# Kernel optimization log

Hardware: AMD Instinct MI355X
Metric: run time of the kernel (lower is better)

## Reference

```python
import jax, jax.numpy as jnp
from jax import lax
import numpy as np

D_MODEL = 2048
BATCH = 4
SEQ = 8192
DEPTH = 4

GRID_W = 64
CTX_LEN = 256
HEAD_DIM = 128
ROPE_THETA = 10000.0

RET_HEADS = 4
RET_DIM = RET_HEADS * HEAD_DIM
RET_CHUNK = 128
SWA_HEADS = 6
SWA_KV_HEADS = 2
SWA_GROUP = SWA_HEADS // SWA_KV_HEADS
SWA_WINDOW = 128
SWA_BLOCK = 128
MLA_HEADS = 6
MLA_Q_RANK = 512
MLA_KV_RANK = 256
MLA_NOPE_DIM = 128
MLA_ROPE_DIM = 64
MLA_V_DIM = 128
MLA_Q_BLOCK = 128
MLA_SCALE = (MLA_NOPE_DIM + MLA_ROPE_DIM) ** -0.5

MIX_WIDTH = RET_DIM + SWA_HEADS * HEAD_DIM + MLA_HEADS * MLA_V_DIM
IN_SPLITS = (RET_DIM, RET_DIM, RET_DIM, RET_DIM,
             SWA_HEADS * HEAD_DIM, SWA_KV_HEADS * HEAD_DIM, SWA_KV_HEADS * HEAD_DIM,
             MLA_Q_RANK, MLA_KV_RANK, MLA_ROPE_DIM)
IN_WIDTH = 4 * RET_DIM + (SWA_HEADS + 2 * SWA_KV_HEADS) * HEAD_DIM + MLA_Q_RANK + MLA_KV_RANK + MLA_ROPE_DIM

D_FF = 5632
CONV_W = 3
N_MOD = 6
LN_EPS = 1e-5
RMS_EPS = 1e-6
NEG_INF = -1e30
DEEPNORM_ALPHA = (2 * DEPTH) ** 0.25
DEEPNORM_BETA = (8 * DEPTH) ** -0.25


def layer_norm(x, g, b):
    xf = x.astype(jnp.float32)
    mu = jnp.mean(xf, -1, keepdims=True)
    var = jnp.mean(jnp.square(xf - mu), -1, keepdims=True)
    return ((xf - mu) * lax.rsqrt(var + LN_EPS)).astype(x.dtype) * g + b


def rms_norm(x, g=None):
    xf = x.astype(jnp.float32)
    y = (xf * lax.rsqrt(jnp.mean(jnp.square(xf), -1, keepdims=True) + RMS_EPS)).astype(x.dtype)
    return y if g is None else y * g


def heads(t, n):
    return t.reshape(t.shape[:-1] + (n, t.shape[-1] // n))


def axial_rope_tables(n_tokens, dim):
    rows = n_tokens // GRID_W
    r, cc = jnp.meshgrid(jnp.arange(rows, dtype=jnp.float32), jnp.arange(GRID_W, dtype=jnp.float32), indexing="ij")
    r = r.reshape(-1)
    cc = cc.reshape(-1)
    n_freq = dim // 4
    inv = ROPE_THETA ** (-jnp.arange(n_freq, dtype=jnp.float32) / n_freq)
    ang_r = r[:, None] * inv
    ang_c = cc[:, None] * inv
    ang = jnp.concatenate([ang_r, ang_r, ang_c, ang_c], axis=-1)
    return jnp.cos(ang), jnp.sin(ang)


def apply_rope(x, cos, sin):
    nq = x.shape[-1] // 4
    xr = x.reshape(x.shape[:-1] + (2, 2, nq))
    rot = jnp.stack([-xr[..., 1, :], xr[..., 0, :]], axis=-2).reshape(x.shape)
    return x * cos[:, None, :].astype(x.dtype) + rot * sin[:, None, :].astype(x.dtype)


def retention_scan(q, k, v, log_gamma, state0):
    B, L, H, dk = q.shape
    dv = v.shape[-1]
    C = RET_CHUNK
    N = L // C
    dt = q.dtype
    qc = q.reshape(B, N, C, H, dk)
    kc = k.reshape(B, N, C, H, dk)
    vc = v.reshape(B, N, C, H, dv)
    pos = jnp.arange(C, dtype=jnp.float32)
    diff = pos[:, None] - pos[None, :]
    intra = jnp.where(diff >= 0, jnp.exp(log_gamma[:, None, None] * jnp.maximum(diff, 0.0)), 0.0).astype(dt)
    q_decay = jnp.exp(log_gamma[:, None] * (pos + 1.0)).astype(dt)
    k_decay = jnp.exp(log_gamma[:, None] * (C - 1.0 - pos)).astype(dt)
    chunk_decay = jnp.exp(log_gamma * C).astype(dt)[None, :, None, None]
    scores = jnp.einsum("bnihd,bnjhd->bnhij", qc, kc) * intra
    inner = jnp.einsum("bnhij,bnjhe->bnihe", scores, vc)
    kv = jnp.einsum("bnjhd,bnjhe,hj->nbhde", kc, vc, k_decay)

    def step(s, kv_n):
        return chunk_decay * s + kv_n, s

    s_final, s_in = lax.scan(step, state0, kv)
    cross = jnp.einsum("bnihd,nbhde,hi->bnihe", qc, s_in, q_decay)
    return (inner + cross).reshape(B, L, H, dv), s_final


def retention_bidir(q, k, v, lg_f, lg_b, s0_f, s0_b):
    out_f, s_f = retention_scan(q, k, v, lg_f, s0_f)
    out_b, s_b = retention_scan(q[:, ::-1], k[:, ::-1], v[:, ::-1], lg_b, s0_b)
    return out_f + out_b[:, ::-1], s_f, s_b


def softmax_with_sink(s, sink_kg):
    col = jnp.broadcast_to(sink_kg[:, :, None, None], s.shape[:-1] + (1,))
    p = jax.nn.softmax(jnp.concatenate([s, col], axis=-1), axis=-1)
    return p[..., :-1]


def swa_latent(q, k, v, k_ctx, v_ctx, sink_kg):
    B, L, H, d = q.shape
    Cb = SWA_BLOCK
    N = L // Cb
    qb = q.reshape(B, N, Cb, SWA_KV_HEADS, SWA_GROUP, d)

    def band(t):
        tp = jnp.pad(t, ((0, 0), (Cb, Cb), (0, 0), (0, 0))).reshape(B, N + 2, Cb, SWA_KV_HEADS, d)
        return jnp.concatenate([tp[:, :-2], tp[:, 1:-1], tp[:, 2:]], axis=2)

    kw, vw = band(k), band(v)
    scale = d ** -0.5
    s_loc = jnp.einsum("bnqkgd,bnskd->bnkgqs", qb, kw).astype(jnp.float32) * scale
    n_i = jnp.arange(N)[:, None, None]
    q_i = jnp.arange(Cb)[None, :, None]
    s_j = jnp.arange(3 * Cb)[None, None, :]
    key_pos = n_i * Cb + s_j - Cb
    valid = (jnp.abs(key_pos - (n_i * Cb + q_i)) <= SWA_WINDOW) & (key_pos >= 0) & (key_pos < L)
    s_loc = jnp.where(valid[None, :, None, None], s_loc, NEG_INF)
    s_ctx = jnp.einsum("bnqkgd,btkd->bnkgqt", qb, k_ctx).astype(jnp.float32) * scale
    p = softmax_with_sink(jnp.concatenate([s_loc, s_ctx], axis=-1), sink_kg).astype(v.dtype)
    out = (jnp.einsum("bnkgqs,bnskd->bnqkgd", p[..., :3 * Cb], vw)
           + jnp.einsum("bnkgqt,btkd->bnqkgd", p[..., 3 * Cb:], v_ctx))
    return out.reshape(B, L, H * d)


def swa_context(q, k, v, sink_kg):
    B, T, H, d = q.shape
    qg = q.reshape(B, T, SWA_KV_HEADS, SWA_GROUP, d)
    s = jnp.einsum("btkgd,bskd->bkgts", qg, k).astype(jnp.float32) * d ** -0.5
    p = softmax_with_sink(s, sink_kg).astype(v.dtype)
    return jnp.einsum("bkgts,bskd->btkgd", p, v).reshape(B, T, H * d)


def mla_project(cq, ckv, kr, q_norm, w_uq, kv_norm, w_ukv, cos, sin):
    B, L, _ = cq.shape
    q = (rms_norm(cq, q_norm) @ w_uq).reshape(B, L, MLA_HEADS, MLA_NOPE_DIM + MLA_ROPE_DIM)
    q_nope, q_rope = q[..., :MLA_NOPE_DIM], q[..., MLA_NOPE_DIM:]
    kv = (rms_norm(ckv, kv_norm) @ w_ukv).reshape(B, L, MLA_HEADS, MLA_NOPE_DIM + MLA_V_DIM)
    k_nope, v = kv[..., :MLA_NOPE_DIM], kv[..., MLA_NOPE_DIM:]
    k_rope = kr[:, :, None, :]
    if cos is not None:
        q_rope = apply_rope(q_rope, cos, sin)
        k_rope = apply_rope(k_rope, cos, sin)
    return q_nope, q_rope, k_nope, k_rope[:, :, 0], v


def mla_attend(q_nope, q_rope, k_nope, k_rope, v):
    s = (jnp.einsum("bqhd,bshd->bhqs", q_nope, k_nope)
         + jnp.einsum("bqhr,bsr->bhqs", q_rope, k_rope)).astype(jnp.float32) * MLA_SCALE
    p = jax.nn.softmax(s, axis=-1).astype(v.dtype)
    return jnp.einsum("bhqs,bshd->bqhd", p, v)


def mla_latent(qn, qr, kn, kr, v):
    B, L, H, _ = qn.shape
    N = L // MLA_Q_BLOCK

    def blocks(t):
        return jnp.moveaxis(t.reshape((B, N, MLA_Q_BLOCK) + t.shape[2:]), 1, 0)

    out = lax.map(lambda qs: mla_attend(qs[0], qs[1], kn, kr, v), (blocks(qn), blocks(qr)))
    return jnp.moveaxis(out, 0, 1).reshape(B, L, H * MLA_V_DIM)


def conv_ffn(h, w_up, conv_w, conv_b, w_down):
    L = h.shape[1]
    u, g = jnp.split(h @ w_up, 2, axis=-1)
    pad = CONV_W // 2
    gp = jnp.pad(g, ((0, 0), (pad, pad), (0, 0)))
    g = sum(gp[:, j:j + L] * conv_w[j] for j in range(CONV_W)) + conv_b
    return (jax.nn.silu(g) * u) @ w_down


def setup_inputs(seed: int = 0) -> dict:
    key = jax.random.key(seed)
    ks = jax.random.split(key, 24)
    f32 = jnp.float32

    def nrm(k, shape, scale):
        return jax.random.normal(k, shape, f32) * scale

    gam = 1.0 - 2.0 ** (-5.0 - np.arange(RET_HEADS))
    logit = jnp.asarray(np.log(gam / (1.0 - gam)), f32)
    return {
        "x": nrm(ks[0], (BATCH, SEQ, D_MODEL), 1.0),
        "c": nrm(ks[1], (BATCH, D_MODEL), 1.0),
        "ctx": nrm(ks[2], (BATCH, CTX_LEN, D_MODEL), 1.0),
        "c_ctx": nrm(ks[3], (D_MODEL,), 1.0),
        "ada_w": nrm(ks[4], (DEPTH, D_MODEL, N_MOD * D_MODEL), 0.5 * D_MODEL ** -0.5),
        "ada_b": nrm(ks[5], (DEPTH, N_MOD * D_MODEL), 0.02),
        "w_in": nrm(ks[6], (DEPTH, D_MODEL, IN_WIDTH), D_MODEL ** -0.5),
        "ret_decay_fwd": logit + nrm(ks[7], (DEPTH, RET_HEADS), 0.1),
        "ret_decay_bwd": logit + nrm(ks[8], (DEPTH, RET_HEADS), 0.1),
        "swa_sink": nrm(ks[9], (DEPTH, SWA_HEADS), 0.5),
        "mla_q_norm": 1.0 + nrm(ks[10], (DEPTH, MLA_Q_RANK), 0.02),
        "mla_w_uq": nrm(ks[11], (DEPTH, MLA_Q_RANK, MLA_HEADS * (MLA_NOPE_DIM + MLA_ROPE_DIM)), MLA_Q_RANK ** -0.5),
        "mla_kv_norm": 1.0 + nrm(ks[12], (DEPTH, MLA_KV_RANK), 0.02),
        "mla_w_ukv": nrm(ks[13], (DEPTH, MLA_KV_RANK, MLA_HEADS * (MLA_NOPE_DIM + MLA_V_DIM)), MLA_KV_RANK ** -0.5),
        "w_o": nrm(ks[14], (DEPTH, MIX_WIDTH, D_MODEL), DEEPNORM_BETA * MIX_WIDTH ** -0.5),
        "ln1_g": 1.0 + nrm(ks[15], (DEPTH, D_MODEL), 0.02),
        "ln1_b": nrm(ks[16], (DEPTH, D_MODEL), 0.02),
        "ffn_w_up": nrm(ks[17], (DEPTH, D_MODEL, 2 * D_FF), D_MODEL ** -0.5),
        "ffn_conv_w": nrm(ks[18], (DEPTH, CONV_W, D_FF), CONV_W ** -0.5),
        "ffn_conv_b": nrm(ks[19], (DEPTH, D_FF), 0.02),
        "ffn_w_down": nrm(ks[20], (DEPTH, D_FF, D_MODEL), DEEPNORM_BETA * D_FF ** -0.5),
        "ln2_g": 1.0 + nrm(ks[21], (DEPTH, D_MODEL), 0.02),
        "ln2_b": nrm(ks[22], (DEPTH, D_MODEL), 0.02),
    }


def reference(x, c, ctx, c_ctx, ada_w, ada_b, w_in, ret_decay_fwd, ret_decay_bwd, swa_sink,
              mla_q_norm, mla_w_uq, mla_kv_norm, mla_w_ukv, w_o, ln1_g, ln1_b,
              ffn_w_up, ffn_conv_w, ffn_conv_b, ffn_w_down, ln2_g, ln2_b):
    B, L, _ = x.shape
# ... rest of the reference not shown
```

## Files before the change

kernel.hip:

```cpp
#include <hip/hip_runtime.h>
#include <cstdio>
#include <cstdint>

#define LAS __attribute__((address_space(3)))
typedef unsigned short bf16_t;
typedef short bf16x8 __attribute__((ext_vector_type(8)));
typedef short s16x4 __attribute__((ext_vector_type(4)));
typedef float f32x4 __attribute__((ext_vector_type(4)));
typedef float f32x16 __attribute__((ext_vector_type(16)));
typedef unsigned u32x4 __attribute__((ext_vector_type(4)));
typedef unsigned u32x2 __attribute__((ext_vector_type(2)));

#ifndef MK_ONE_LAUNCH
#define MK_ONE_LAUNCH 1
#endif

constexpr int D = 2048, NB = 4, SEQ = 8192, DEPTH = 4, CTXL = 256;
constexpr int NLAT = NB * SEQ, NCTX = NB * CTXL, NROWS = NLAT + NCTX;
constexpr int INW = 4160, INWP = 4352, DFF = 5632, DFF2 = 11264;
constexpr int QUPW = 1152, QUPWP = 1280, KVUPW = 1536;
constexpr int NMOD = 6, MODW = NMOD * D;
constexpr float LN_EPS = 1e-5f, RMS_EPS = 1e-6f;
constexpr float ALPHA = 1.6817928305074292f;
constexpr float KSCALE = 0.08838834764831845f;
// ... 243 lines not shown
    __device__ __forceinline__ void operator()(const f32x4 (&acc)[2][2][4][2], const Unit& u, int wr, int wc, int fr, int fq) const {
        asm volatile("" : "+v"(fr), "+v"(fq));
        const int pn = u.pn; const bool lat = u.pm < 128;
        const int row0 = u.pm * BM + wr * 64 + fr;
        if (pn == 16) {
            if (wc < 2) {
#pragma unroll
                for (int ai = 0; ai < 2; ++ai)
#pragma unroll
                    for (int m = 0; m < 4; ++m) {
                        const int row = row0 + ai * HALF + m * 16; const f32x4 v0 = acc[ai][0][m][0], v1 = acc[ai][0][m][1]; f32x4 o0 = v0, o1 = v1;
                        if (lat) { const int pos = row & (SEQ - 1), tp = wc ? (pos & 63) : (pos >> 6);
                            const f32x4 c = *(const f32x4*)(tmc + tp * 16 + 4 * fq), s = *(const f32x4*)(tms + tp * 16 + 4 * fq);
                            o0 = v0 * c - v1 * s; o1 = v1 * c + v0 * s; }
                        bf16_t* rp = P + (size_t)row * INW + 4096 + 32 * wc + 4 * fq;
                        st_bf16x4(rp, o0); st_bf16x4(rp + 16, o1);
                        asm volatile("" ::: "memory");
                    }
            }
            return;
        }
        const bool roped = (pn < 4) || (pn >= 8 && pn < 12);
        if (roped) {
            const float sc = (pn == 2 || pn == 3) ? KSCALE : 1.0f;
            const int colb = pn * BM + 128 * (wc >> 1) + 64 * (wc & 1) + 8 * fq;
#pragma unroll
            for (int ai = 0; ai < 2; ++ai)
#pragma unroll
                for (int m = 0; m < 4; ++m) {
                    const int row = row0 + ai * HALF + m * 16; const int pos = row & (SEQ - 1), tp = (wc & 1) ? (pos & 63) : (pos >> 6);
                    u32x4 w0, w1;
#pragma unroll
                    for (int n = 0; n < 2; ++n) {
                        f32x4 c = (f32x4){1.f, 1.f, 1.f, 1.f}, s = (f32x4){0.f, 0.f, 0.f, 0.f};
                        if (lat) { c = *(const f32x4*)(thc + tp * 32 + 8 * fq + 4 * n); s = *(const f32x4*)(ths + tp * 32 + 8 * fq + 4 * n); }
                        const f32x4 v0 = acc[ai][0][m][n] * sc, v1 = acc[ai][1][m][n] * sc;
                        const f32x4 o0 = v0 * c - v1 * s, o1 = v1 * c + v0 * s;
                        w0[2 * n] = cvtpk(o0[0], o0[1]); w0[2 * n + 1] = cvtpk(o0[2], o0[3]); w1[2 * n] = cvtpk(o1[0], o1[1]); w1[2 * n + 1] = cvtpk(o1[2], o1[3]);
                    }
                    bf16_t* rp = P + (size_t)row * INW + colb;
                    *(u32x4*)rp = w0; *(u32x4*)(rp + 32) = w1;
                    asm volatile("" ::: "memory");
                }
            return;
        }
#pragma unroll
        for (int ai = 0; ai < 2; ++ai)
#pragma unroll
            for (int m = 0; m < 4; ++m) {
                const int row = row0 + ai * HALF + m * 16; bf16_t* rp = P + (size_t)row * INW + pn * BM + wc * 32 + 8 * fq; float ss = 0.f;
#pragma unroll
                for (int bj = 0; bj < 2; ++bj) { const f32x4 v0 = acc[ai][bj][m][0], v1 = acc[ai][bj][m][1];
                    u32x4 w; w[0] = cvtpk(v0[0], v0[1]); w[1] = cvtpk(v0[2], v0[3]); w[2] = cvtpk(v1[0], v1[1]); w[3] = cvtpk(v1[2], v1[3]);
                    *(u32x4*)(rp + bj * HALF) = w;
                    ss += ((v0[0] * v0[0] + v0[1] * v0[1]) + (v0[2] * v0[2] + v0[3] * v0[3])) + ((v1[0] * v1[0] + v1[1] * v1[1]) + (v1[2] * v1[2] + v1[3] * v1[3])); }
                if (pn >= 13 && pn <= 15) { ss += __shfl_xor(ss, 16); ss += __shfl_xor(ss, 32); if (fq == 0) RS[(size_t)row * 12 + (pn - 13) * 4 + wc] = ss; }
            }
    }
};
struct EpiQup {
    bf16_t* Q; const float* RS; const float* tmc; const float* tms;
    __device__ __forceinline__ void operator()(const f32x4 (&acc)[2][2][4][2], const Unit& u, int wr, int wc, int fr, int fq) const {
        asm volatile("" : "+v"(fr), "+v"(fq));
        const int pn = u.pn; const bool lat = u.pm < 128; const int row0 = u.pm * BM + wr * 64 + fr;
#pragma unroll
        for (int ai = 0; ai < 2; ++ai)
#pragma unroll
            for (int m = 0; m < 4; ++m) {
                const int row = row0 + ai * HALF + m * 16; const f32x4 r0 = *(const f32x4*)(RS + (size_t)row * 12), r1 = *(const f32x4*)(RS + (size_t)row * 12 + 4);
                const float rs = 1.0f / sqrtf(((r0[0] + r0[1]) + (r0[2] + r0[3]) + (r1[0] + r1[1]) + (r1[2] + r1[3])) * (1.0f / 512.0f) + RMS_EPS);
                const int pos = row & (SEQ - 1), tp = (wc & 1) ? (pos & 63) : (pos >> 6);
                const f32x4 c = *(const f32x4*)(tmc + tp * 16 + 4 * fq), s = *(const f32x4*)(tms + tp * 16 + 4 * fq);
#pragma unroll
                for (int bj = 0; bj < 2; ++bj) {
                    const int colb = pn * BM + bj * HALF + wc * 32; if (colb >= QUPW) continue;
                    const int c64 = 4 * pn + 2 * bj + (wc >> 1);
                    const f32x4 v0 = acc[ai][bj][m][0] * rs, v1 = acc[ai][bj][m][1] * rs; f32x4 o0 = v0, o1 = v1;
                    if (lat && (c64 % 3) == 2) { o0 = v0 * c - v1 * s; o1 = v1 * c + v0 * s; }
                    bf16_t* rp = Q + (size_t)row * QUPW + colb + 4 * fq; st_bf16x4(rp, o0); st_bf16x4(rp + 16, o1);
                }
                asm volatile("" ::: "memory");
            }
    }
};
struct EpiKvup {
    bf16_t* KV; const float* RS;
    __device__ __forceinline__ void operator()(const f32x4 (&acc)[2][2][4][2], const Unit& u, int wr, int wc, int fr, int fq) const {
        asm volatile("" : "+v"(fr), "+v"(fq));
        const int row0 = u.pm * BM + wr * 64 + fr;
#pragma unroll
        for (int ai = 0; ai < 2; ++ai)
#pragma unroll
            for (int m = 0; m < 4; ++m) {
                const int row = row0 + ai * HALF + m * 16; const f32x4 r0 = *(const f32x4*)(RS + (size_t)row * 12 + 8);
                const float rs = 1.0f / sqrtf(((r0[0] + r0[1]) + (r0[2] + r0[3])) * (1.0f / 256.0f) + RMS_EPS);
                bf16_t* rp = KV + (size_t)row * KVUPW + u.pn * BM + wc * 32 + 8 * fq;
#pragma unroll
                for (int bj = 0; bj < 2; ++bj) { const f32x4 v0 = acc[ai][bj][m][0] * rs, v1 = acc[ai][bj][m][1] * rs;
                    u32x4 w; w[0] = cvtpk(v0[0], v0[1]); w[1] = cvtpk(v0[2], v0[3]); w[2] = cvtpk(v1[0], v1[1]); w[3] = cvtpk(v1[2], v1[3]);
                    *(u32x4*)(rp + bj * HALF) = w; }
                asm volatile("" ::: "memory");
            }
    }
};
struct EpiMix {
    bf16_t* MIX; int chunk; int dry;
    __device__ __forceinline__ void operator()(const f32x4 (&acc)[2][2][4][2], const Unit& u, int wr, int wc, int fr, int fq) const {
        asm volatile("" : "+v"(fr), "+v"(fq));
        if (dry) { float s = 0.f;
#pragma unroll
            for (int ai = 0; ai < 2; ++ai)
#pragma unroll
                for (int bj = 0; bj < 2; ++bj)
#pragma unroll
                    for (int m = 0; m < 4; ++m)
#pragma unroll
                        for (int n = 0; n < 2; ++n) s += (acc[ai][bj][m][n][0] + acc[ai][bj][m][n][1]) + (acc[ai][bj][m][n][2] + acc[ai][bj][m][n][3]);
            if (s == 123456.789f) MIX[0] = (bf16_t)1; return; }
        const int pmg = chunk < 0 ? u.pm : (u.pm < 64 ? 64 * chunk + u.pm : 128 + (u.pm - 64));
        const int row0 = pmg * BM + wr * 64 + fr;
#pragma unroll
        for (int ai = 0; ai < 2; ++ai)
#pragma unroll
            for (int m = 0; m < 4; ++m) { bf16_t* rp = MIX + (size_t)(row0 + ai * HALF + m * 16) * D + u.pn * BM + wc * 32 + 8 * fq;
#pragma unroll
                for (int bj = 0; bj < 2; ++bj) { const f32x4 v0 = acc[ai][bj][m][0], v1 = acc[ai][bj][m][1];
                    u32x4 w; w[0] = cvtpk(v0[0], v0[1]); w[1] = cvtpk(v0[2], v0[3]); w[2] = cvtpk(v1[0], v1[1]); w[3] = cvtpk(v1[2], v1[3]);
                    *(u32x4*)(rp + bj * HALF) = w; } }
    }
};
struct EpiUpConv {
    bf16_t* ACTc; float* SB; const float* cw; const float* cb; int chunk;
    static __device__ __forceinline__ float lane_prev(float x) { return __builtin_bit_cast(float, __builtin_amdgcn_update_dpp(0, __builtin_bit_cast(int, x), 0x121, 0xf, 0xf, false)); }
    static __device__ __forceinline__ float lane_next(float x) { return __builtin_bit_cast(float, __builtin_amdgcn_update_dpp(0, __builtin_bit_cast(int, x), 0x12f, 0xf, 0xf, false)); }
    __device__ __forceinline__ void operator()(const f32x4 (&acc)[2][2][4][2], const Unit& u, int wr, int wc, int fr, int fq) const {
        asm volatile("" : "+v"(fr), "+v"(fq));
        const int lpm = u.pm < 128 ? u.pm - 64 * chunk : 64 + (u.pm - 128);
        const int f0 = u.pn * 128 + wc * 32 + 8 * fq;
        f32x4 w0[2], w1[2], w2[2], bb[2];
#pragma unroll
        for (int n = 0; n < 2; ++n) { w0[n] = *(const f32x4*)(cw + f0 + 4 * n); w1[n] = *(const f32x4*)(cw + DFF + f0 + 4 * n); w2[n] = *(const f32x4*)(cw + 2 * DFF + f0 + 4 * n); bb[n] = *(const f32x4*)(cb + f0 + 4 * n); }
#pragma unroll
        for (int ai = 0; ai < 2; ++ai) {
            const int rg = lpm * BM + ai * HALF + wr * 64;
            const int smask = rg < FCH_LAT ? (SEQ - 1) : (CTXL - 1);
            const bool seq_first = (rg & smask) == 0, seq_last = ((rg + 63) & smask) == smask;
#pragma unroll
            for (int m = 0; m < 4; ++m) {
                u32x4 ow;
#pragma unroll
                for (int n = 0; n < 2; ++n) {
                    f32x4 gp, gn;
#pragma unroll
                    for (int e = 0; e < 4; ++e) {
                        const float pa_ = lane_prev(acc[ai][1][m][n][e]), pb_ = m > 0 ? lane_prev(acc[ai][1][m > 0 ? m - 1 : 0][n][e]) : 0.f;
                        const float na_ = lane_next(acc[ai][1][m][n][e]), nb_ = m < 3 ? lane_next(acc[ai][1][m < 3 ? m + 1 : 3][n][e]) : 0.f;
                        gp[e] = fr > 0 ? pa_ : pb_; gn[e] = fr < 15 ? na_ : nb_;
                    }
                    const f32x4 gc = acc[ai][1][m][n], uu = acc[ai][0][m][n];
                    const f32x4 z = w0[n] * gp + w1[n] * gc + w2[n] * gn + bb[n];
                    ow[2 * n] = cvtpk(silu_f(z[0]) * uu[0], silu_f(z[1]) * uu[1]); ow[2 * n + 1] = cvtpk(silu_f(z[2]) * uu[2], silu_f(z[3]) * uu[3]);
                    if (m == 0 && fr == 0) { float* sp = SB + ((size_t)(0 * NGRP + (rg >> 6)) * 3) * DFF + f0 + 4 * n; *(f32x4*)(sp + 2 * DFF) = gc; if (!seq_first) { *(f32x4*)sp = z; *(f32x4*)(sp + DFF) = uu; } }
                    if (m == 3 && fr == 15) { float* sp = SB + ((size_t)(1 * NGRP + (rg >> 6)) * 3) * DFF + f0 + 4 * n; *(f32x4*)(sp + 2 * DFF) = gc; if (!seq_last) { *(f32x4*)sp = z; *(f32x4*)(sp + DFF) = uu; } }
                }
                *(u32x4*)(ACTc + (size_t)(rg + 16 * m + fr) * DFF + f0) = ow;
            }
            asm volatile("" ::: "memory");
        }
    }
};
}

#define SBAR() __builtin_amdgcn_sched_barrier(0)
__device__ __forceinline__ int crow(int r, int hi) { return (r & 3) + 8 * (r >> 2) + 4 * hi; }
template <int DQK> __device__ __forceinline__ int kswz(int row, int cb) {
    return row * (DQK * 2 + 16) + cb;
}
__device__ __forceinline__ int v_st(int k, int c) { const int kk = (k & ~0xC) | ((k & 4) << 1) | ((k & 8) >> 1); return ((kk >> 3) * 4 + (c >> 5)) * 512 + ((kk & 7) * 32 + (c & 31)) * 2; }
__device__ __forceinline__ int v_rd_base(int lane) { return ((lane & 3) << 3) | (((lane >> 2) & 3) << 6) | (((lane >> 4) & 1) << 5) | (((lane >> 5) & 1) << 8); }
constexpr int v_rd_off(int d0, int ks, int half) { return d0 * 512 + ks * 4096 + half * 2048; }
template <int OFF> __device__ __forceinline__ s16x4 tr_read(int vb) {
    s16x4 r; asm volatile("ds_read_b64_tr_b16 %0, %1 offset:%2" : "=&v"(r) : "v"(vb), "i"(OFF) : "memory"); return r;
}
#define PKLH(L, H) (bf16x8){L[0], L[1], L[2], L[3], H[0], H[1], H[2], H[3]}
template <int D0> __device__ __forceinline__ void pv_one(f32x16& od, int vb, bf16x8 pa0, bf16x8 pa1, bf16x8 pa2, bf16x8 pa3) {
    const s16x4 l0 = tr_read<v_rd_off(D0, 0, 0)>(vb), h0 = tr_read<v_rd_off(D0, 0, 1)>(vb), l1 = tr_read<v_rd_off(D0, 1, 0)>(vb), h1 = tr_read<v_rd_off(D0, 1, 1)>(vb);
    const s16x4 l2 = tr_read<v_rd_off(D0, 2, 0)>(vb), h2 = tr_read<v_rd_off(D0, 2, 1)>(vb), l3 = tr_read<v_rd_off(D0, 3, 0)>(vb), h3 = tr_read<v_rd_off(D0, 3, 1)>(vb);
    asm volatile("s_waitcnt lgkmcnt(0)" ::: "memory"); SBAR();
    od = __builtin_amdgcn_mfma_f32_32x32x16_bf16(pa0, PKLH(l0, h0), od, 0, 0, 0);
    od = __builtin_amdgcn_mfma_f32_32x32x16_bf16(pa1, PKLH(l1, h1), od, 0, 0, 0);
    od = __builtin_amdgcn_mfma_f32_32x32x16_bf16(pa2, PKLH(l2, h2), od, 0, 0, 0);
    od = __builtin_amdgcn_mfma_f32_32x32x16_bf16(pa3, PKLH(l3, h3), od, 0, 0, 0);
}
__device__ __forceinline__ void pv_d0(f32x16* o, int vb, bf16x8 pa0, bf16x8 pa1, bf16x8 pa2, bf16x8 pa3) {
    pv_one<0>(o[0], vb, pa0, pa1, pa2, pa3); pv_one<1>(o[1], vb, pa0, pa1, pa2, pa3); pv_one<2>(o[2], vb, pa0, pa1, pa2, pa3); pv_one<3>(o[3], vb, pa0, pa1, pa2, pa3);
}
template <int DQK> __device__ __forceinline__ void qkt(f32x16& p0, f32x16& p1, const char* Ks, const bf16x8* qr, int r32, int hi) {
    constexpr int NS = DQK / 16;
    p0 = f32x16{}; p1 = f32x16{};
    bf16x8 b0[NS], b1[NS];
#pragma unroll
    for (int d0 = 0; d0 < NS; ++d0) { const int cb = (d0 * 16 + hi * 8) * 2;
        b0[d0] = *reinterpret_cast<const bf16x8*>(Ks + kswz<DQK>(r32, cb));
        b1[d0] = *reinterpret_cast<const bf16x8*>(Ks + kswz<DQK>(32 + r32, cb)); }
#pragma unroll
    for (int d0 = 0; d0 < NS; ++d0) {
        p0 = __builtin_amdgcn_mfma_f32_32x32x16_bf16(b0[d0], qr[d0], p0, 0, 0, 0);
        p1 = __builtin_amdgcn_mfma_f32_32x32x16_bf16(b1[d0], qr[d0], p1, 0, 0, 0); }
#ifndef QKT_AHEAD
#define QKT_AHEAD 3
#endif
    __builtin_amdgcn_sched_group_barrier(0x100, 2 * QKT_AHEAD, 0);
#pragma unroll
    for (int d0 = 0; d0 < NS - QKT_AHEAD; ++d0) { __builtin_amdgcn_sched_group_barrier(0x008, 2, 0); __builtin_amdgcn_sched_group_barrier(0x100, 2, 0); }
    __builtin_amdgcn_sched_group_barrier(0x008, 2 * QKT_AHEAD, 0);
}
#define PK4(P, BASE, OUT) do { const unsigned a0_ = cvtpk(P[BASE + 0], P[BASE + 1]), a1_ = cvtpk(P[BASE + 2], P[BASE + 3]);   \
    const unsigned b0_ = cvtpk(P[BASE + 4], P[BASE + 5]), b1_ = cvtpk(P[BASE + 6], P[BASE + 7]);                              \
    auto r0_ = __builtin_amdgcn_permlane32_swap(a0_, b0_, false, false); auto r1_ = __builtin_amdgcn_permlane32_swap(a1_, b1_, false, false); \
    u32x4 w_ = {r0_[0], r1_[0], r0_[1], r1_[1]}; OUT = *reinterpret_cast<bf16x8*>(&w_); } while (0)

template <int SC1000> struct SmC { };
constexpr float THR = 8.f;
__device__ __forceinline__ void partialSM(f32x16& p0, f32x16& p1, float& m_reg, float& mn, float& alpha, const float C, const float thr_raw) {
    float pmax = p0[0];
#pragma unroll
    for (int r = 1; r < 16; ++r) pmax = fmaxf(pmax, p0[r]);
#pragma unroll
    for (int r = 0; r < 16; ++r) pmax = fmaxf(pmax, p1[r]);
    { auto rr = __builtin_amdgcn_permlane32_swap(__float_as_uint(pmax), __float_as_uint(pmax), false, false);
      pmax = fmaxf(__uint_as_float(rr[0]), __uint_as_float(rr[1])); }
    if (__builtin_expect(__all(pmax - m_reg <= thr_raw), 1)) { mn = m_reg; alpha = 1.f; }
    else { mn = fmaxf(m_reg, pmax); alpha = __builtin_amdgcn_exp2f((m_reg - mn) * C); m_reg = mn; }
    const float mnC = -mn * C;
#pragma unroll
    for (int r = 0; r < 16; ++r) p0[r] = fmaf(p0[r], C, mnC);
#pragma unroll
    for (int r = 0; r < 16; ++r) p1[r] = fmaf(p1[r], C, mnC);
#pragma unroll
    for (int r = 0; r < 16; ++r) p0[r] = __builtin_amdgcn_exp2f(p0[r]);
}
__device__ __forceinline__ void finishSM(f32x16& p0, f32x16& p1, float alpha, float& l_reg, bf16x8& pa0, bf16x8& pa1, bf16x8& pa2, bf16x8& pa3) {
#pragma unroll
    for (int r = 0; r < 16; ++r) p1[r] = __builtin_amdgcn_exp2f(p1[r]);
    float ps = 0;
#pragma unroll
    for (int r = 0; r < 16; ++r) ps += p0[r];
#pragma unroll
    for (int r = 0; r < 16; ++r) ps += p1[r];
    { auto rr = __builtin_amdgcn_permlane32_swap(__float_as_uint(ps), __float_as_uint(ps), false, false);
      ps = __uint_as_float(rr[0]) + __uint_as_float(rr[1]); }
    l_reg = l_reg * alpha + ps;
    PK4(p0, 0, pa0); PK4(p0, 8, pa1); PK4(p1, 0, pa2); PK4(p1, 8, pa3);
}

constexpr int KVBLK = 64;
struct AttnArgs {
    const bf16_t* Q; int ldq;
    const bf16_t* K; int ldk;
    const bf16_t* KR; int ldkr;
    const bf16_t* V; int ldv;
    bf16_t* O; int ldo;
    int nt;
    int seg0_tiles, seg0_row, seg1_row;
    int qpos0;
    int masked;
    float sink_l2; int has_sink;
    float C;
};
template <int DQK>
__device__ __forceinline__ void attn_body(const AttnArgs& a, char* lds) {
    constexpr int SHM_V = KVBLK * 128 * 2, SHM_K = KVBLK * (DQK * 2 + 16);
    const int tid = otid(), wid = tid >> 6, lane = tid & 63, r32 = lane & 31, hi = lane >> 5;
    char* V_lds = lds; char* K_lds = lds + 2 * SHM_V;
    float* ws = (float*)(lds + 2 * SHM_V + 2 * SHM_K) + wid * 64; float* li_l = ws; float* al_l = ws + 32;
    float m_reg = -1e30f, l_reg = 0; f32x16 o[4] = {}; bf16x8 qr[DQK / 16];
    const float C = a.C, thr_raw = THR * LOG2E / a.C;
    const bf16_t* Qw = a.Q + (long)(wid * 32 + r32) * a.ldq + hi * 8;
#pragma unroll
    for (int d0 = 0; d0 < DQK / 16; ++d0) qr[d0] = *reinterpret_cast<const bf16x8*>(Qw + d0 * 16);
    const int sr = tid >> 4, sc = (tid & 15) * 8, vst0 = v_st(sr, sc), vst1 = v_st(32 + sr, sc);
    const int kst0 = kswz<DQK>(sr, sc * 2), kst1 = kswz<DQK>(32 + sr, sc * 2);
    const int sr2 = tid >> 3, sc2 = (tid & 7) * 8, kst2 = (DQK == 192) ? kswz<DQK>(sr2, 256 + sc2 * 2) : 0;
    const int vb0 = (int)(uintptr_t)V_lds + v_rd_base(lane);
    bf16x8 vs0, vs1, ks0, ks1, ks2;
    __syncthreads();
#define TILE_ROW(j) ((j) < a.seg0_tiles ? a.seg0_row + 64 * (j) : ((a.masked && (unsigned)(a.qpos0 - 128 + 64 * ((j) - a.seg0_tiles)) >= (unsigned)SEQ) ? a.seg0_row : a.seg1_row + 64 * ((j) - a.seg0_tiles)))
#define SLOAD(j) do { const long kr_ = TILE_ROW(j); \
    vs0 = *reinterpret_cast<const bf16x8*>(a.V + (kr_ + sr) * a.ldv + sc); vs1 = *reinterpret_cast<const bf16x8*>(a.V + (kr_ + 32 + sr) * a.ldv + sc); \
    ks0 = *reinterpret_cast<const bf16x8*>(a.K + (kr_ + sr) * a.ldk + sc); ks1 = *reinterpret_cast<const bf16x8*>(a.K + (kr_ + 32 + sr) * a.ldk + sc); \
    if (DQK == 192) ks2 = *reinterpret_cast<const bf16x8*>(a.KR + (kr_ + sr2) * a.ldkr + sc2); } while (0)
#define SWRITE(b) do { *(bf16x8*)(V_lds + (b) * SHM_V + vst0) = vs0; *(bf16x8*)(V_lds + (b) * SHM_V + vst1) = vs1; \
    *(bf16x8*)(K_lds + (b) * SHM_K + kst0) = ks0; *(bf16x8*)(K_lds + (b) * SHM_K + kst1) = ks1; \
    if (DQK == 192) *(bf16x8*)(K_lds + (b) * SHM_K + kst2) = ks2; } while (0)
#define SWAIT() asm volatile("s_waitcnt vmcnt(0)" ::: "memory")
#define RESC(al) do { if (__any((al) < 1.f)) { if (hi == 0) al_l[r32] = (al); asm volatile("s_waitcnt lgkmcnt(0)" ::: "memory"); \
    _Pragma("unroll") for (int d = 0; d < 4; ++d) _Pragma("unroll") for (int r = 0; r < 16; ++r) o[d][r] *= al_l[crow(r, hi)]; } } while (0)
#define MASK(P0, P1, j) do { if (a.masked && (j) >= a.seg0_tiles) { const int kp0_ = a.qpos0 - 128 + 64 * ((j) - a.seg0_tiles), qp_ = a.qpos0 + wid * 32 + r32; \
    const bool tv_ = (unsigned)kp0_ < (unsigned)SEQ; \
    _Pragma("unroll") for (int r = 0; r < 16; ++r) { const int d0_ = kp0_ + crow(r, hi) - qp_, d1_ = d0_ + 32; \
        P0[r] = (tv_ && d0_ <= 128 && d0_ >= -128) ? P0[r] : -1e30f; P1[r] = (tv_ && d1_ <= 128 && d1_ >= -128) ? P1[r] : -1e30f; } } } while (0)
    f32x16 pA0, pA1; float mnA, alA; bf16x8 pa0, pa1, pa2, pa3; const int NT = a.nt;
    const int wu = __builtin_amdgcn_readfirstlane(wid);
    SLOAD(0); SWAIT(); SWRITE(0); __syncthreads();
    for (int j = 0; j < NT; ++j) {
        const int b = j & 1;
        if (j + 1 < NT) SLOAD(j + 1);
        bool skip = false;
        if (a.masked && j >= a.seg0_tiles) { const int kp0_ = a.qpos0 - 128 + 64 * (j - a.seg0_tiles), q0_ = a.qpos0 + wu * 32;
            skip = ((unsigned)kp0_ >= (unsigned)SEQ) || (kp0_ + 63 < q0_ - 128) || (kp0_ > q0_ + 31 + 128); }
        if (!skip) {
        SBAR(); qkt<DQK>(pA0, pA1, K_lds + b * SHM_K, qr, r32, hi); MASK(pA0, pA1, j);
        partialSM(pA0, pA1, m_reg, mnA, alA, C, thr_raw);
        RESC(alA);
        finishSM(pA0, pA1, alA, l_reg, pa0, pa1, pa2, pa3); SBAR();
        pv_d0(o, vb0 + b * SHM_V, pa0, pa1, pa2, pa3);
        }
        if (j + 1 < NT) { SWAIT(); SWRITE(b ^ 1); }
        __syncthreads();
    }
    if (a.has_sink) l_reg += __builtin_amdgcn_exp2f(a.sink_l2 - m_reg * C);
    if (hi == 0) li_l[r32] = l_reg; asm volatile("s_waitcnt lgkmcnt(0)" ::: "memory");
    float rli[16];
#pragma unroll
    for (int r = 0; r < 16; ++r) rli[r] = __builtin_amdgcn_rcpf(li_l[crow(r, hi)]);
    __syncthreads();
    { unsigned short* stg = (unsigned short*)(lds + wid * 8704);
#pragma unroll
      for (int r = 0; r < 16; ++r) { const int orow = crow(r, hi);
#pragma unroll
          for (int d0 = 0; d0 < 4; ++d0) stg[orow * 136 + d0 * 32 + r32] = (unsigned short)(cvtpk(o[d0][r] * rli[r], 0.f) & 0xffffu); }
      asm volatile("s_waitcnt lgkmcnt(0)" ::: "memory");
      bf16_t* Ow = a.O + (long)(wid * 32) * a.ldo;
#pragma unroll
      for (int i = 0; i < 8; ++i) { const int q = lane + 64 * i, row = q >> 4, c8 = (q & 15) * 8;
          *(u32x4*)(Ow + (long)row * a.ldo + c8) = *(const u32x4*)(stg + row * 136 + c8); } }
#undef TILE_ROW
#undef SLOAD
#undef SWRITE
#undef SWAIT
#undef RESC
#undef MASK
}

__device__ __forceinline__ int ret_row0(int bb, int n) { return n == 32 ? NLAT + bb * CTXL : bb * SEQ + n * 256; }
__device__ __forceinline__ float log2_sigmoid(float x) { return -log1pf(__expf(-x)) * LOG2E; }

__device__ __forceinline__ void ret_kv_unit(const bf16_t* PROJ, float* KVS, int bb, int h, int n, float lgf2, float lgb2, char* lds) {
    const int tid = otid(), wid = tid >> 6, lane = tid & 63, r32 = lane & 31, hi = lane >> 5;
    const int dir = wid >> 2, ablk = wid & 3;
    const int sr = tid >> 4, sc = (tid & 15) * 8, vst0 = v_st(sr, sc), vst1 = v_st(32 + sr, sc);
    const long R0 = ret_row0(bb, n);
    const bf16_t* Kg = PROJ + R0 * INW + 512 + h * 128; const bf16_t* Vg = PROJ + R0 * INW + 1024 + h * 128;
    const int vbK = (int)(uintptr_t)lds + dir * 16384 + v_rd_base(lane) + ablk * 512;
    const int vbV = (int)(uintptr_t)lds + 32768 + v_rd_base(lane);
    f32x16 acc[4] = {};
    u32x4 kq[2]; bf16x8 vq[2];
#pragma unroll
    for (int i = 0; i < 2; ++i) { const int j = sr + 32 * i; kq[i] = *reinterpret_cast<const u32x4*>(Kg + (long)j * INW + sc); vq[i] = *reinterpret_cast<const bf16x8*>(Vg + (long)j * INW + sc); }
    for (int t = 0; t < 4; ++t) {
        __syncthreads();
#pragma unroll
        for (int i = 0; i < 2; ++i) {
            const int j = 64 * t + sr + 32 * i;
            const u32x4 kv = kq[i];
            const bf16x8 vv = vq[i];
            const float kf = __builtin_amdgcn_exp2f(lgf2 * (float)(255 - j)), kb = __builtin_amdgcn_exp2f(lgb2 * (float)j);
            u32x4 wf, wb;
#pragma unroll
            for (int e = 0; e < 4; ++e) { const float lo = bflo(kv[e]), hh = bfhi(kv[e]); wf[e] = cvtpk(lo * kf, hh * kf); wb[e] = cvtpk(lo * kb, hh * kb); }
            const int vo = i ? vst1 : vst0;
            *(u32x4*)(lds + vo) = wf; *(u32x4*)(lds + 16384 + vo) = wb; *(bf16x8*)(lds + 32768 + vo) = vv;
        }
        if (t < 3) {
#pragma unroll
            for (int i = 0; i < 2; ++i) { const int j = 64 * (t + 1) + sr + 32 * i; kq[i] = *reinterpret_cast<const u32x4*>(Kg + (long)j * INW + sc); vq[i] = *reinterpret_cast<const bf16x8*>(Vg + (long)j * INW + sc); }
        }
        __syncthreads();
#define RKV_STEP(KS) do { \
        const s16x4 al_ = tr_read<v_rd_off(0, KS, 0)>(vbK), ah_ = tr_read<v_rd_off(0, KS, 1)>(vbK); \
        const s16x4 l0_ = tr_read<v_rd_off(0, KS, 0)>(vbV), h0_ = tr_read<v_rd_off(0, KS, 1)>(vbV), l1_ = tr_read<v_rd_off(1, KS, 0)>(vbV), h1_ = tr_read<v_rd_off(1, KS, 1)>(vbV); \
        const s16x4 l2_ = tr_read<v_rd_off(2, KS, 0)>(vbV), h2_ = tr_read<v_rd_off(2, KS, 1)>(vbV), l3_ = tr_read<v_rd_off(3, KS, 0)>(vbV), h3_ = tr_read<v_rd_off(3, KS, 1)>(vbV); \
        asm volatile("s_waitcnt lgkmcnt(0)" ::: "memory"); SBAR(); \
        const bf16x8 af_ = PKLH(al_, ah_); \
        acc[0] = __builtin_amdgcn_mfma_f32_32x32x16_bf16(af_, PKLH(l0_, h0_), acc[0], 0, 0, 0); \
        acc[1] = __builtin_amdgcn_mfma_f32_32x32x16_bf16(af_, PKLH(l1_, h1_), acc[1], 0, 0, 0); \
        acc[2] = __builtin_amdgcn_mfma_f32_32x32x16_bf16(af_, PKLH(l2_, h2_), acc[2], 0, 0, 0); \
        acc[3] = __builtin_amdgcn_mfma_f32_32x32x16_bf16(af_, PKLH(l3_, h3_), acc[3], 0, 0, 0); } while (0)
        RKV_STEP(0); RKV_STEP(1); RKV_STEP(2); RKV_STEP(3);
#undef RKV_STEP
    }
    float* outp = KVS + ((((size_t)bb * 4 + h) * 2 + dir) * 33 + n) * 16384;
#pragma unroll
    for (int r = 0; r < 16; ++r) { const int dk = 32 * ablk + crow(r, hi);
#pragma unroll
        for (int d = 0; d < 4; ++d) outp[dk * 128 + 32 * d + r32] = acc[d][r]; }
}

__device__ __forceinline__ void ret_scan(const float* KVS, bf16_t* SIN, const float* dec_f, const float* dec_b, int gtid, int gthreads) {
    for (int it = gtid; it < NB * 4 * 2 * 4096; it += gthreads) {
        const int e4 = it & 4095, dir = (it >> 12) & 1, h = (it >> 13) & 3, bb = it >> 15;
        const float lg2 = log2_sigmoid(dir ? dec_b[h] : dec_f[h]); const float cd = __builtin_amdgcn_exp2f(lg2 * 256.0f);
        const size_t base = ((((size_t)bb * 4 + h) * 2 + dir) * 33) * 16384 + (size_t)e4 * 4;
        f32x4 s = *(const f32x4*)(KVS + base + (size_t)32 * 16384);
        *(u32x2*)(SIN + base + (size_t)32 * 16384) = (u32x2){0u, 0u};
        for (int nb = 0; nb < 4; ++nb) {
            f32x4 kv[8];
#pragma unroll
            for (int q = 0; q < 8; ++q) { const int n = dir ? 31 - (nb * 8 + q) : nb * 8 + q; kv[q] = *(const f32x4*)(KVS + base + (size_t)n * 16384); }
#pragma unroll
            for (int q = 0; q < 8; ++q) { const int n = dir ? 31 - (nb * 8 + q) : nb * 8 + q;
                st_bf16x4(SIN + base + (size_t)n * 16384, s); s = s * cd + kv[q]; }
        }
    }
}

__device__ __forceinline__ void ret_out_unit(const bf16_t* PROJ, const bf16_t* SIN, bf16_t* Y, int bb, int h, int n, float lgf2, float lgb2, char* lds) {
    const int tid = otid(), wid = tid >> 6, lane = tid & 63, r32 = lane & 31, hi = lane >> 5;
    const int sr = tid >> 4, sc = (tid & 15) * 8, vst0 = v_st(sr, sc), vst1 = v_st(32 + sr, sc);
    const int kst0 = kswz<128>(sr, sc * 2), kst1 = kswz<128>(32 + sr, sc * 2);
    const long R0 = ret_row0(bb, n);
    const bf16_t* Qg = PROJ + R0 * INW + h * 128; const bf16_t* Kg = Qg + 512; const bf16_t* Vg = Qg + 1024; const bf16_t* Gg = Qg + 1536;
    char* K_lds = lds; char* V_lds = lds + 17408;
    const int vb0 = (int)(uintptr_t)V_lds + v_rd_base(lane);
    bf16x8 qr[8];
    const bf16_t* Qw = Qg + (long)(wid * 32 + r32) * INW + hi * 8;
#pragma unroll
    for (int d0 = 0; d0 < 8; ++d0) qr[d0] = *reinterpret_cast<const bf16x8*>(Qw + d0 * 16);
    f32x16 o[4] = {};
    const int iq = wid * 32 + r32;
    const bf16_t* S0 = SIN + ((((size_t)bb * 4 + h) * 2) * 33 + n) * 16384;
    bf16x8 kq[2], vq[2];
#pragma unroll
    for (int i = 0; i < 2; ++i) { const int j = sr + 32 * i; kq[i] = *reinterpret_cast<const bf16x8*>(Kg + (long)j * INW + sc); vq[i] = *reinterpret_cast<const bf16x8*>(Vg + (long)j * INW + sc); }
    for (int t = 0; t < 4; ++t) {
        __syncthreads();
#pragma unroll
        for (int i = 0; i < 2; ++i) { *(bf16x8*)(K_lds + (i ? kst1 : kst0)) = kq[i]; *(bf16x8*)(V_lds + (i ? vst1 : vst0)) = vq[i]; }
        if (t < 3) {
#pragma unroll
            for (int i = 0; i < 2; ++i) { const int j = 64 * (t + 1) + sr + 32 * i; kq[i] = *reinterpret_cast<const bf16x8*>(Kg + (long)j * INW + sc); vq[i] = *reinterpret_cast<const bf16x8*>(Vg + (long)j * INW + sc); }
        } else if (n != 32) {
#pragma unroll
            for (int i = 0; i < 2; ++i) vq[i] = *reinterpret_cast<const bf16x8*>(S0 + (sr + 32 * i) * 128 + sc);
        }
        __syncthreads();
        f32x16 p0, p1; qkt<128>(p0, p1, K_lds, qr, r32, hi);
#pragma unroll
        for (int r = 0; r < 16; ++r) {
            const int d0 = iq - (64 * t + crow(r, hi)), d1 = d0 - 32;
            const float m0 = d0 > 0 ? __builtin_amdgcn_exp2f(lgf2 * (float)d0) : (d0 < 0 ? __builtin_amdgcn_exp2f(lgb2 * (float)(-d0)) : 2.0f);
            const float m1 = d1 > 0 ? __builtin_amdgcn_exp2f(lgf2 * (float)d1) : (d1 < 0 ? __builtin_amdgcn_exp2f(lgb2 * (float)(-d1)) : 2.0f);
            p0[r] *= m0; p1[r] *= m1;
        }
        bf16x8 pa0, pa1, pa2, pa3; PK4(p0, 0, pa0); PK4(p0, 8, pa1); PK4(p1, 0, pa2); PK4(p1, 8, pa3);
        pv_d0(o, vb0, pa0, pa1, pa2, pa3);
    }
    if (n != 32) {
#pragma unroll
        for (int s4 = 0; s4 < 4; ++s4) {
            const int dir = s4 >> 1, ts = s4 & 1;
            const float qd = dir ? __builtin_amdgcn_exp2f(lgb2 * (float)(256 - iq)) : __builtin_amdgcn_exp2f(lgf2 * (float)(iq + 1));
            __syncthreads();
#pragma unroll
            for (int i = 0; i < 2; ++i) *(bf16x8*)(V_lds + (i ? vst1 : vst0)) = vq[i];
            if (s4 < 3) { const int d2 = (s4 + 1) >> 1, t2 = (s4 + 1) & 1; const bf16_t* Sn = S0 + (size_t)d2 * 33 * 16384;
#pragma unroll
                for (int i = 0; i < 2; ++i) vq[i] = *reinterpret_cast<const bf16x8*>(Sn + (64 * t2 + sr + 32 * i) * 128 + sc); }
            bf16x8 qs[4];
#pragma unroll
            for (int k = 0; k < 4; ++k) { const u32x4 w = *reinterpret_cast<const u32x4*>(&qr[4 * ts + k]); u32x4 x;
#pragma unroll
                for (int e = 0; e < 4; ++e) x[e] = cvtpk(bflo(w[e]) * qd, bfhi(w[e]) * qd);
                qs[k] = *reinterpret_cast<bf16x8*>(&x); }
            __syncthreads();
            pv_d0(o, vb0, qs[0], qs[1], qs[2], qs[3]);
        }
    }
    __syncthreads();
    { unsigned short* stg = (unsigned short*)(lds + wid * 8704);
#pragma unroll
      for (int r = 0; r < 16; ++r) {
          float ss = (o[0][r] * o[0][r] + o[1][r] * o[1][r]) + (o[2][r] * o[2][r] + o[3][r] * o[3][r]);
          ss += __shfl_xor(ss, 1); ss += __shfl_xor(ss, 2); ss += __shfl_xor(ss, 4); ss += __shfl_xor(ss, 8); ss += __shfl_xor(ss, 16);
          const float rn = 1.0f / sqrtf(ss * (1.0f / 128.0f) + RMS_EPS);
#pragma unroll
          for (int d = 0; d < 4; ++d) stg[crow(r, hi) * 136 + 32 * d + r32] = (unsigned short)(cvtpk(o[d][r] * rn, 0.f) & 0xffffu);
      }
      asm volatile("s_waitcnt lgkmcnt(0)" ::: "memory");
#pragma unroll
      for (int i = 0; i < 8; ++i) { const int q = lane + 64 * i, row = q >> 4, c8 = (q & 15) * 8;
          const u32x4 gw = *(const u32x4*)(Gg + (long)(wid * 32 + row) * INW + c8);
          const u32x4 xw = *(const u32x4*)(stg + row * 136 + c8);
          u32x4 ow;
#pragma unroll
          for (int e = 0; e < 4; ++e) ow[e] = cvtpk(silu_f(bflo(gw[e])) * bflo(xw[e]), silu_f(bfhi(gw[e])) * bfhi(xw[e]));
          *(u32x4*)(Y + (R0 + wid * 32 + row) * D + h * 128 + c8) = ow; } }
}

struct Params {
    const float* in[23];
    float* out; unsigned char* ws;
    int ph_lo, ph_hi, bar_region, pad;
};
enum { I_X = 0, I_C, I_CTX, I_CCTX, I_ADAW, I_ADAB, I_WIN, I_DECF, I_DECB, I_SINK, I_QNORM, I_WUQ, I_KVNORM, I_WUKV, I_WO, I_LN1G, I_LN1B, I_WUP, I_CONVW, I_CONVB, I_WDN, I_LN2G, I_LN2B };

__device__ __forceinline__ int win_src_col(int p) {
    if (p >= INW) return -1;
    if (p >= 4096) return p;
    const int pn = p >> 8;
    if (pn < 4 || (pn >= 8 && pn < 12)) {
        const int bj = (p >> 7) & 1, x = p & 127, wc = x >> 5, nn = (x >> 4) & 1, q = x & 15;
        return (p & ~255) + 128 * (wc >> 1) + 64 * (wc & 1) + 32 * bj + 8 * (q >> 2) + 4 * nn + (q & 3);
    }
    return (p & ~31) + 8 * ((p & 15) >> 2) + 4 * ((p >> 4) & 1) + (p & 3);
}
__device__ __forceinline__ int wup_src_col(int p) {
    const int pn = p >> 8, bj = (p >> 7) & 1, x = p & 127, wc = x >> 5, nn = (x >> 4) & 1, q = x & 15, fq = q >> 2, j = q & 3;
    const int f = 128 * pn + 32 * wc + 8 * fq + 4 * nn + j;
    return bj ? DFF + f : f;
}
__device__ __forceinline__ void cvt_item(const float* W, int K, int N, bf16_t* Bt, int mode, const float* kscale, int item, int nkt, float* scr, int lane) {
    const int pt = item / nkt, kt = item - pt * nkt, p0 = pt * 32, k0 = kt * 64;
    const int p = p0 + (lane & 31);
    const int src = mode == 1 ? win_src_col(p) : (mode == 2 ? wup_src_col(p) : (mode == 3 ? ((p & ~31) + 8 * ((p & 15) >> 2) + 4 * ((p >> 4) & 1) + (p & 3)) : (p < N ? p : -1)));
    const float* wp = W + (size_t)(k0 + (lane >> 5)) * N + (src >= 0 ? src : 0);
    float v[32];
#pragma unroll
    for (int i = 0; i < 32; ++i) v[i] = src >= 0 ? wp[(size_t)(2 * i) * N] : 0.f;
    if (kscale) {
#pragma unroll
        for (int i = 0; i < 32; ++i) v[i] *= kscale[k0 + 2 * i + (lane >> 5)];
    }
#pragma unroll
    for (int i = 0; i < 32; ++i) scr[(2 * i + (lane >> 5)) * 33 + (lane & 31)] = v[i];
    asm volatile("s_waitcnt lgkmcnt(0)" ::: "memory");
    const int c = lane & 7;
#pragma unroll
    for (int j = 0; j < 4; ++j) { const int n = (lane >> 3) + 8 * j; const float* s = scr + (8 * c) * 33 + n;
        u32x4 o; o[0] = cvtpk(s[0 * 33], s[1 * 33]); o[1] = cvtpk(s[2 * 33], s[3 * 33]); o[2] = cvtpk(s[4 * 33], s[5 * 33]); o[3] = cvtpk(s[6 * 33], s[7 * 33]);
        *(u32x4*)(Bt + (size_t)(p0 + n) * K + k0 + 8 * c) = o; }
    asm volatile("s_waitcnt lgkmcnt(0)" ::: "memory");
}

__device__ __forceinline__ void ln_phase(const bf16_t* X, const bf16_t* MIX, float* dstf, bf16_t* dsth, bf16_t* H, const float* g, const float* b,
                                         const float* gate, const float* sc, const float* sh, int nrows, int bid, int G, char* lds) {
    const int tid = otid(), lane = tid & 63, wid = __builtin_amdgcn_readfirstlane(tid >> 6);
    float* L = (float*)lds;
    __syncthreads();
    for (int i = tid; i < D; i += 512) { L[i] = g[i]; L[D + i] = b[i]; }
    const int ngroups = nrows >> 3, grp0 = (int)(((long)bid * ngroups) / G), nsteps = (int)(((long)(bid + 1) * ngroups) / G) - grp0; int s_cur = -1;
#define LN_ROW(k) ((grp0 + (k)) * 8 + wid)
#define LN_LOAD(XA, MA, ROW) do { const bf16_t* xr_ = X + (size_t)(ROW) * D + 4 * lane; const bf16_t* mr_ = MIX + (size_t)(ROW) * D + 4 * lane; \
    _Pragma("unroll") for (int j = 0; j < 8; ++j) { XA[j] = *(const u32x2*)(xr_ + 256 * j); MA[j] = *(const u32x2*)(mr_ + 256 * j); } } while (0)
#define LN_SVEC(k) do { const int s_ = mod_index((grp0 + (k)) * 8); \
    if (s_ != s_cur) { __syncthreads(); \
        { float gv_[4], sv_[4], hv_[4]; \
          _Pragma("unroll") for (int q_ = 0; q_ < 4; ++q_) { const int i = tid + 512 * q_; gv_[q_] = gate[(size_t)s_ * MODW + i]; sv_[q_] = H ? sc[(size_t)s_ * MODW + i] : 0.f; hv_[q_] = H ? sh[(size_t)s_ * MODW + i] : 0.f; } \
          _Pragma("unroll") for (int q_ = 0; q_ < 4; ++q_) { const int i = tid + 512 * q_; L[2 * D + i] = gv_[q_] + 1.0f; L[3 * D + i] = sv_[q_] + 1.0f; L[4 * D + i] = hv_[q_]; } } \
        s_cur = s_; __syncthreads(); } } while (0)
#define LN_COMP(XA, MA, ROW) do { \
    f32x4 v[8]; float sum = 0.f; \
    _Pragma("unroll") for (int j = 0; j < 8; ++j) { const int c = 4 * lane + 256 * j; \
        const f32x4 mv = (f32x4){bflo(MA[j][0]), bfhi(MA[j][0]), bflo(MA[j][1]), bfhi(MA[j][1])}; \
        v[j] = cvt_f16x4(XA[j]) * ALPHA + *(const f32x4*)(L + 2 * D + c) * mv; sum += (v[j][0] + v[j][1]) + (v[j][2] + v[j][3]); } \
    const float mean = wave_sum(sum) * (1.0f / D); float s2 = 0.f; \
    _Pragma("unroll") for (int j = 0; j < 8; ++j) { v[j] = v[j] - mean; s2 += (v[j][0] * v[j][0] + v[j][1] * v[j][1]) + (v[j][2] * v[j][2] + v[j][3] * v[j][3]); } \
    const float rstd = 1.0f / sqrtf(wave_sum(s2) * (1.0f / D) + LN_EPS); \
    _Pragma("unroll") for (int j = 0; j < 8; ++j) { const int c = 4 * lane + 256 * j; \
        const f32x4 y = v[j] * rstd * *(const f32x4*)(L + c) + *(const f32x4*)(L + D + c); \
        if (dstf) *(f32x4*)(dstf + (size_t)(ROW) * D + c) = y; else st_f16x4(dsth + (size_t)(ROW) * D + c, y); \
        if (H) st_bf16x4(H + (size_t)(ROW) * D + c, y * *(const f32x4*)(L + 3 * D + c) + *(const f32x4*)(L + 4 * D + c)); } } while (0)
    u32x2 xa[8], xb[8], ma[8], mb[8];
    if (LN_ROW(0) < nrows) LN_LOAD(xa, ma, LN_ROW(0));
    for (int k = 0; k < nsteps; k += 2) {
        LN_SVEC(k);
        if (k + 1 < nsteps && LN_ROW(k + 1) < nrows) LN_LOAD(xb, mb, LN_ROW(k + 1));
        SBAR();
        if (LN_ROW(k) < nrows) LN_COMP(xa, ma, LN_ROW(k));
        if (k + 1 < nsteps) {
            LN_SVEC(k + 1);
            if (k + 2 < nsteps && LN_ROW(k + 2) < nrows) LN_LOAD(xa, ma, LN_ROW(k + 2));
            SBAR();
            if (LN_ROW(k + 1) < nrows) LN_COMP(xb, mb, LN_ROW(k + 1));
        }
    }
#undef LN_ROW
#undef LN_LOAD
#undef LN_SVEC
#undef LN_COMP
}

__global__ void __launch_bounds__(512, 2) fwd_kernel(Params p) {
    extern __shared__ __attribute__((aligned(16))) unsigned char lds_raw[];
    LAS unsigned char* ldsl = (LAS unsigned char*)lds_raw;
    char* lds = (char*)lds_raw;
    if (threadIdx.x < 4) ((volatile LAS unsigned*)(ldsl + 131072))[threadIdx.x] = 0u;
    __syncthreads();
    XcdBarrier bar; bar.bar = (unsigned*)(p.ws + WS_CTL) + (size_t)p.bar_region * 4096; bar.x = 0; bar.st = (volatile LAS unsigned*)(ldsl + 131072);
    if (p.ph_hi - p.ph_lo > 1) bar = xcd_barrier_post(bar.bar, (volatile LAS unsigned*)(ldsl + 131072));

    int g = 0, lcur = 0;
#ifndef DUPMASK
#define DUPMASK 0
#endif
#define NREP(k) (1 + ((DUPMASK >> (k)) & 1))
#ifndef PHMASK
#define PHMASK 0xffff
#endif
#ifndef SUBMASK
#define SUBMASK 0xffff
#endif
#define SUB(k) ((SUBMASK >> (k)) & 1)
#define PH_BEGIN(k) if (((PHMASK >> (k)) & 1) && g >= p.ph_lo && g < p.ph_hi) { \
    int bid = blockIdx.x, G = gridDim.x; asm volatile("" : "+s"(bid), "+s"(G)); const int NGW = G * 8, gthreads = G * 512; (void)NGW; (void)gthreads; \
    const int tid = otid(), lane = tid & 63, wid = __builtin_amdgcn_readfirstlane(tid >> 6); const int gw = bid * 8 + wid, gtid = bid * 512 + tid; (void)lane; (void)gw; (void)gtid; \
    size_t wsoff_ = 0; asm volatile("" : "+s"(wsoff_)); unsigned char* ws = p.ws + wsoff_; \
    float* MOD = (float*)(ws + WS_MOD); float* ROPE = (float*)(ws + WS_ROPE); float* RS = (float*)(ws + WS_RS); float* SM = (float*)(ws + WS_SM); (void)SM; \
    float* thc = ROPE, *ths = ROPE + 4096, *tmc = ROPE + 8192, *tms = ROPE + 8192 + 2048; \
    bf16_t* WB = (bf16_t*)(ws + WS_W); float* X = (float*)(ws + WS_X); bf16_t* XH = (bf16_t*)(ws + WS_X); (void)XH; bf16_t* H = (bf16_t*)(ws + WS_H); bf16_t* Y = (bf16_t*)(ws + WS_Y); \
    bf16_t* PROJ = (bf16_t*)(ws + WS_PROJ); bf16_t* QUP = (bf16_t*)(ws + WS_QUP); bf16_t* KVUP = (bf16_t*)(ws + WS_KVUP); \
    float* KVS = (float*)(ws + WS_KVS); bf16_t* SIN = (bf16_t*)(ws + WS_SIN); bf16_t* ACT0 = (bf16_t*)(ws + WS_ACT0); bf16_t* ACT1 = (bf16_t*)(ws + WS_ACT1); float* SB = (float*)(ws + WS_SB); bf16_t* MIX = (bf16_t*)(ws + WS_MIX); (void)MIX; \
    const bf16_t* wl = WB + (size_t)lcur * W_LAYER; const float* modl = MOD + (size_t)lcur * 5 * MODW; \
// ... 247 lines not shown
```

Measured before the change: 17.99 ms.

## Freeze softmax max after first tile with overflow-checked fallback pass

Measured after the change: 17.83 ms. No clear change (-0.9%).

```diff
diff --git a/kernel.hip b/kernel.hip
--- a/kernel.hip
+++ b/kernel.hip
@@ -569,23 +569,55 @@
         P0[r] = (tv_ && d0_ <= 128 && d0_ >= -128) ? P0[r] : -1e30f; P1[r] = (tv_ && d1_ <= 128 && d1_ >= -128) ? P1[r] : -1e30f; } } } while (0)
     f32x16 pA0, pA1; float mnA, alA; bf16x8 pa0, pa1, pa2, pa3; const int NT = a.nt;
     const int wu = __builtin_amdgcn_readfirstlane(wid);
-    SLOAD(0); SWAIT(); SWRITE(0); __syncthreads();
-    for (int j = 0; j < NT; ++j) {
-        const int b = j & 1;
-        if (j + 1 < NT) SLOAD(j + 1);
-        bool skip = false;
-        if (a.masked && j >= a.seg0_tiles) { const int kp0_ = a.qpos0 - 128 + 64 * (j - a.seg0_tiles), q0_ = a.qpos0 + wu * 32;
-            skip = ((unsigned)kp0_ >= (unsigned)SEQ) || (kp0_ + 63 < q0_ - 128) || (kp0_ > q0_ + 31 + 128); }
-        if (!skip) {
-        SBAR(); qkt<DQK>(pA0, pA1, K_lds + b * SHM_K, qr, r32, hi); MASK(pA0, pA1, j);
-        partialSM(pA0, pA1, m_reg, mnA, alA, C, thr_raw);
-        RESC(alA);
-        finishSM(pA0, pA1, alA, l_reg, pa0, pa1, pa2, pa3); SBAR();
-        pv_d0(o, vb0 + b * SHM_V, pa0, pa1, pa2, pa3);
-        }
-        if (j + 1 < NT) { SWAIT(); SWRITE(b ^ 1); }
+    volatile int* vflag = (volatile int*)(lds + 2 * SHM_V + 2 * SHM_K + 8 * 256);
+#define TILE_BODY(CLASSIC) { \
+        const int b = j & 1; \
+        if (j + 1 < NT) SLOAD(j + 1); \
+        bool skip = false;        \
+        if (a.masked && j >= a.seg0_tiles) { const int kp0_ = a.qpos0 - 128 + 64 * (j - a.seg0_tiles), q0_ = a.qpos0 + wu * 32; \
+            skip = ((unsigned)kp0_ >= (unsigned)SEQ) || (kp0_ + 63 < q0_ - 128) || (kp0_ > q0_ + 31 + 128); } \
+        if (!skip) { \
+            SBAR(); qkt<DQK>(pA0, pA1, K_lds + b * SHM_K, qr, r32, hi); MASK(pA0, pA1, j); \
+            if (CLASSIC) { \
+                partialSM(pA0, pA1, m_reg, mnA, alA, C, thr_raw); \
+                RESC(alA); \
+                finishSM(pA0, pA1, alA, l_reg, pa0, pa1, pa2, pa3); \
+            } else { \
+                const float mnC_ = -m_reg * C; float ps_ = 0.f; \
+                _Pragma("unroll") for (int r = 0; r < 16; ++r) pA0[r] = __builtin_amdgcn_exp2f(fmaf(pA0[r], C, mnC_)); \
+                _Pragma("unroll") for (int r = 0; r < 16; ++r) pA1[r] = __builtin_amdgcn_exp2f(fmaf(pA1[r], C, mnC_)); \
+                _Pragma("unroll") for (int r = 0; r < 16; ++r) ps_ += pA0[r]; \
+                _Pragma("unroll") for (int r = 0; r < 16; ++r) ps_ += pA1[r]; \
+                { auto rr = __builtin_amdgcn_permlane32_swap(__float_as_uint(ps_), __float_as_uint(ps_), false, false); ps_ = __uint_as_float(rr[0]) + __uint_as_float(rr[1]); } \
+                bad |= !__all(ps_ <= 256.0f); \
+                l_reg += ps_; \
+                PK4(pA0, 0, pa0); PK4(pA0, 8, pa1); PK4(pA1, 0, pa2); PK4(pA1, 8, pa3); \
+            } \
+            SBAR(); \
+            pv_d0(o, vb0 + b * SHM_V, pa0, pa1, pa2, pa3); \
+        } \
+        if (j + 1 < NT) { SWAIT(); SWRITE(b ^ 1); } \
+        __syncthreads(); }
+    if (tid == 0) *vflag = 0;
+#pragma nounroll
+    for (int pass = 0; pass < 2; ++pass) {
+        int bad = 0;
+        SLOAD(0); SWAIT(); SWRITE(0); __syncthreads();
+        const int jc = pass ? NT : 1;
+#pragma nounroll
+        for (int j = 0; j < jc; ++j) TILE_BODY(1)
+#pragma nounroll
+        for (int j = jc; j < NT; ++j) TILE_BODY(0)
+        if (pass) break;
+        if (bad && lane == 0) *vflag = 1;
         __syncthreads();
-    }
+        if (*vflag == 0) break;
+        __syncthreads();
+        m_reg = -1e30f; l_reg = 0.f;
+#pragma unroll
+        for (int d = 0; d < 4; ++d) o[d] = f32x16{};
+    }
+#undef TILE_BODY
     if (a.has_sink) l_reg += __builtin_amdgcn_exp2f(a.sink_l2 - m_reg * C);
     if (hi == 0) li_l[r32] = l_reg; asm volatile("s_waitcnt lgkmcnt(0)" ::: "memory");
     float rli[16];
```
